# Kernel tuning notes

Hardware: AMD Instinct MI355X
Metric: run time of the kernel (lower is better)

Reference implementation:

```python
"""One inference step (DEPTH = 2 layers) of a hybrid streaming encoder trunk: HGRN2 + S5 parallel branches.

Per layer (pre-norm, plain residual adds):
  h = RMSNorm(x)
  [q, f, i, g | u | gh, gs] = h @ w_in                 (single combined input projection)
  o_h = HGRN2(q, f, i, g)        (8 heads, 128x128 matrix state, lower-bounded forget gate)
  o_s = GLU(GELU(S5(u)))         (64 channel groups of 16, one 64-dim complex diagonal state per group)
  x = x + (sigmoid(gh) * (o_h @ w_bh) + sigmoid(gs) * (o_s @ w_bs)) @ w_out
  x = x + SwiGLU(RMSNorm(x))
final RMSNorm.
Both mixers are per-frame causal recurrences (stricter than chunk-causal), so no positional scheme is used.

Inputs:
  x_prompt    (BATCH, SEQ, D_MODEL)          first SEQ frames of BATCH new streams (zero initial state)
  x_sample    (DEC_BATCH, DEC_SEQ, D_MODEL)  next DEC_SEQ frames of DEC_BATCH running streams
  state_hgrn  (DEPTH, DEC_BATCH, HGRN_HEADS, HGRN_DK, HGRN_DV)  HGRN2 matrix state after PAST_LEN frames
  state_s5_re (DEPTH, DEC_BATCH, S5_GROUPS, S5_STATE)           S5 state, real part
  state_s5_im (DEPTH, DEC_BATCH, S5_GROUPS, S5_STATE)           S5 state, imaginary part
  weights: per-layer arrays with a leading DEPTH axis, plus final_norm (D_MODEL,)
Returns the tuple
  (y_prompt (BATCH, SEQ, D_MODEL),
   y_sample (DEC_BATCH, DEC_SEQ, D_MODEL),
   new_hgrn_prompt  (DEPTH, BATCH, HGRN_HEADS, HGRN_DK, HGRN_DV),
   new_s5_re_prompt (DEPTH, BATCH, S5_GROUPS, S5_STATE),
   new_s5_im_prompt (DEPTH, BATCH, S5_GROUPS, S5_STATE),
   new_hgrn_sample  (DEPTH, DEC_BATCH, HGRN_HEADS, HGRN_DK, HGRN_DV),
   new_s5_re_sample (DEPTH, DEC_BATCH, S5_GROUPS, S5_STATE),
   new_s5_im_sample (DEPTH, DEC_BATCH, S5_GROUPS, S5_STATE))
"""
import jax
import jax.numpy as jnp
from jax import lax
import numpy as np

D_MODEL = 2048
BATCH = 1
SEQ = 16384
DEPTH = 2
DEC_BATCH = 32
DEC_SEQ = 32

CHUNK = 64
D_HGRN = D_MODEL // 2
HGRN_HEADS = 8
HGRN_DK = D_HGRN // HGRN_HEADS
HGRN_DV = D_HGRN // HGRN_HEADS
D_S5 = D_MODEL // 2
S5_GROUP = 16
S5_GROUPS = D_S5 // S5_GROUP
S5_STATE = 64
D_FF = -(-8 * D_MODEL // (3 * 256)) * 256
IN_COLS = 4 * D_HGRN + D_S5 + 2 * D_MODEL
SPLITS = (D_HGRN, 2 * D_HGRN, 3 * D_HGRN, 4 * D_HGRN, 4 * D_HGRN + D_S5, 4 * D_HGRN + D_S5 + D_MODEL)
EPS = 1e-6
DT_MIN = 1e-3
DT_MAX = 1e-1


def rmsnorm(x, w):
    xf = x.astype(jnp.float32)
    xf = xf * lax.rsqrt(jnp.mean(xf * xf, axis=-1, keepdims=True) + EPS)
    return (xf * w.astype(jnp.float32)).astype(x.dtype)


def hgrn_lower_bounds(lb_logits):
    p = jax.nn.softmax(lb_logits.astype(jnp.float32), axis=0)
    cs = jnp.cumsum(p, axis=0)
    return cs - cs[:1]


def hgrn2_chunk(q, k, v, logf, s0):
    c = q.shape[1]
    b = jnp.cumsum(logf, axis=1)
    o_inter = jnp.einsum('bthk,bhkv->bthv', q * jnp.exp(b), s0)
    causal = jnp.tril(jnp.ones((c, c), dtype=bool))
    diff = b[:, :, None] - b[:, None, :]
    decay = jnp.exp(jnp.where(causal[None, :, :, None, None], diff, -jnp.inf))
    scores = jnp.einsum('bthk,bshk,btshk->btsh', q, k, decay)
    o = o_inter + jnp.einsum('btsh,bshv->bthv', scores, v)
    b_last = b[:, -1]
    s_new = jnp.exp(b_last)[..., None] * s0 + jnp.einsum('bshk,bshv->bhkv', k * jnp.exp(b_last[:, None] - b), v)
    return o, s_new


def hgrn2_recurrence(q, k, v, logf, s0):
    bsz, t = q.shape[0], q.shape[1]
    if t <= CHUNK:
        return hgrn2_chunk(q, k, v, logf, s0)
    n = t // CHUNK

    def to_blocks(a):
        return jnp.moveaxis(a.reshape((bsz, n, CHUNK) + a.shape[2:]), 1, 0)

    def step(s, xs):
        qc, kc, vc, fc = xs
        o, s = hgrn2_chunk(qc, kc, vc, fc, s)
        return s, o

    s_fin, o = lax.scan(step, s0, (to_blocks(q), to_blocks(k), to_blocks(v), to_blocks(logf)))
    o = jnp.moveaxis(o, 0, 1).reshape((bsz, t) + o.shape[3:])
    return o, s_fin


def hgrn2_branch(q_lin, f_lin, i_lin, g_lin, lb, gain, s0):
    f32 = jnp.float32
    bsz, t, _ = q_lin.shape
    shp_k = (bsz, t, HGRN_HEADS, HGRN_DK)
    shp_v = (bsz, t, HGRN_HEADS, HGRN_DV)
    z = f_lin.astype(f32)
    logf = jnp.logaddexp(jnp.log(lb), jnp.log1p(-lb) + jax.nn.log_sigmoid(z))
    k = (1.0 - lb) * jax.nn.sigmoid(-z)
    q = q_lin.astype(f32).reshape(shp_k)
    v = jax.nn.silu(i_lin.astype(f32)).reshape(shp_v)
    o, s_new = hgrn2_recurrence(q, k.reshape(shp_k), v, logf.reshape(shp_k), s0.astype(f32))
    o = o * lax.rsqrt(jnp.mean(o * o, axis=-1, keepdims=True) + EPS)
    o = o.reshape(bsz, t, D_HGRN) * gain.astype(f32) * jax.nn.silu(g_lin.astype(f32))
    return o.astype(q_lin.dtype), s_new


def _linear_combine(left, right):
    a_l, b_l = left
    a_r, b_r = right
    return (a_r * a_l, a_r * b_l + b_r)


def s5_branch(u, s_re0, s_im0, a_log_neg_re, a_im, log_dt, b_re, b_im, c_re, c_im, d_skip, w_glu, b_glu):
    f32 = jnp.float32
    bsz, t, _ = u.shape
    uf = u.astype(f32)
    ug = uf.reshape(bsz, t, S5_GROUPS, S5_GROUP)
    lam = lax.complex(-jnp.exp(a_log_neg_re.astype(f32)), a_im.astype(f32))
    dt = jnp.exp(log_dt.astype(f32))[:, None]
    lam_bar = jnp.exp(lam * dt)
    zoh = (lam_bar - 1.0) / lam
    b_bar = zoh[..., None] * lax.complex(b_re.astype(f32), b_im.astype(f32))
    bu = lax.complex(jnp.einsum('gnp,btgp->btgn', b_bar.real, ug),
                     jnp.einsum('gnp,btgp->btgn', b_bar.imag, ug))
    s0 = lax.complex(s_re0.astype(f32), s_im0.astype(f32))
    bu = bu.at[:, 0].add(lam_bar * s0)
    a = jnp.broadcast_to(lam_bar, bu.shape)
    _, xs = lax.associative_scan(_linear_combine, (a, bu), axis=1)
    y = (jnp.einsum('gpn,btgn->btgp', c_re.astype(f32), xs.real)
         - jnp.einsum('gpn,btgn->btgp', c_im.astype(f32), xs.imag))
    y = y.reshape(bsz, t, D_S5) + d_skip.astype(f32) * uf
    y = jax.nn.gelu(y)
    y = y * jax.nn.sigmoid(y @ w_glu.astype(f32) + b_glu.astype(f32))
    s_last = xs[:, -1]
    return y.astype(u.dtype), jnp.real(s_last), jnp.imag(s_last)


def layer(x, s_h, s_re, s_im, lb, norm1, w_in, hgrn_norm, w_bh, a_log_neg_re, a_im, log_dt,
          b_re, b_im, c_re, c_im, d_skip, w_glu, b_glu, w_bs, w_out, norm2, w_gate_up, w_down):
    h = rmsnorm(x, norm1)
    q, f, i, g, u, gh, gs = jnp.split(h @ w_in, SPLITS, axis=-1)
    o_h, s_h_new = hgrn2_branch(q, f, i, g, lb, hgrn_norm, s_h)
    o_s, s_re_new, s_im_new = s5_branch(u, s_re, s_im, a_log_neg_re, a_im, log_dt, b_re, b_im,
                                        c_re, c_im, d_skip, w_glu, b_glu)
    mix = jax.nn.sigmoid(gh) * (o_h @ w_bh) + jax.nn.sigmoid(gs) * (o_s @ w_bs)
    x = x + mix @ w_out
    ga, up = jnp.split(rmsnorm(x, norm2) @ w_gate_up, 2, axis=-1)
    x = x + (jax.nn.silu(ga) * up) @ w_down
    return x, s_h_new, s_re_new, s_im_new


def setup_inputs(seed: int = 0) -> dict:
    key = jax.random.key(seed)
    ks = jax.random.split(key, 26)
    f32 = jnp.float32

    def nrm(k, shape, scale):
        return jax.random.normal(k, shape, f32) * scale

    L, D, G, N, P = DEPTH, D_MODEL, S5_GROUPS, S5_STATE, S5_GROUP
    n_idx = jnp.arange(N, dtype=f32)
    return {
        'x_prompt': nrm(ks[0], (BATCH, SEQ, D), 1.0),
        'x_sample': nrm(ks[1], (DEC_BATCH, DEC_SEQ, D), 1.0),
        'state_hgrn': nrm(ks[2], (L, DEC_BATCH, HGRN_HEADS, HGRN_DK, HGRN_DV), 0.5),
        'state_s5_re': nrm(ks[3], (L, DEC_BATCH, G, N), 0.1),
        'state_s5_im': nrm(ks[4], (L, DEC_BATCH, G, N), 0.1),
        'lb_logits': nrm(ks[5], (L, D_HGRN), 0.5),
        'norm1': 1.0 + nrm(ks[6], (L, D), 0.02),
        'w_in': nrm(ks[7], (L, D, IN_COLS), D ** -0.5),
        'hgrn_norm': 1.0 + nrm(ks[8], (L, D_HGRN), 0.02),
        'w_bh': nrm(ks[9], (L, D_HGRN, D), D_HGRN ** -0.5),
        's5_a_log_neg_re': np.float32(np.log(0.5)) + nrm(ks[10], (L, G, N), 0.02),
        's5_a_im': np.float32(np.pi) * n_idx + nrm(ks[11], (L, G, N), 0.02),
        's5_log_dt': jax.random.uniform(ks[12], (L, G), f32, float(np.log(DT_MIN)), float(np.log(DT_MAX))),
        's5_b_re': nrm(ks[13], (L, G, N, P), (2 * P) ** -0.5),
        's5_b_im': nrm(ks[14], (L, G, N, P), (2 * P) ** -0.5),
        's5_c_re': nrm(ks[15], (L, G, P, N), 0.5),
        's5_c_im': nrm(ks[16], (L, G, P, N), 0.5),
        's5_d': nrm(ks[17], (L, D_S5), 1.0),
        'w_glu': nrm(ks[18], (L, D_S5, D_S5), D_S5 ** -0.5),
        'b_glu': nrm(ks[19], (L, D_S5), 0.02),
        'w_bs': nrm(ks[20], (L, D_S5, D), D_S5 ** -0.5),
        'w_out': nrm(ks[21], (L, D, D), D ** -0.5),
        'norm2': 1.0 + nrm(ks[22], (L, D), 0.02),
        'w_gate_up': nrm(ks[23], (L, D, 2 * D_FF), D ** -0.5),
        'w_down': nrm(ks[24], (L, D_FF, D), D_FF ** -0.5),
        'final_norm': 1.0 + nrm(ks[25], (D,), 0.02),
    }


def reference(x_prompt, x_sample, state_hgrn, state_s5_re, state_s5_im, lb_logits, norm1, w_in,
              hgrn_norm, w_bh, s5_a_log_neg_re, s5_a_im, s5_log_dt, s5_b_re, s5_b_im, s5_c_re, s5_c_im,
              s5_d, w_glu, b_glu, w_bs, w_out, norm2, w_gate_up, w_down, final_norm):
    f32 = jnp.float32
    lbs = hgrn_lower_bounds(lb_logits)

    def trunk(x, s_h, s_re, s_im):
        new_h, new_re, new_im = [], [], []
        for l in range(DEPTH):
            x, sh_l, sre_l, sim_l = layer(
                x, s_h[l], s_re[l], s_im[l], lbs[l], norm1[l], w_in[l], hgrn_norm[l], w_bh[l],
                s5_a_log_neg_re[l], s5_a_im[l], s5_log_dt[l], s5_b_re[l], s5_b_im[l], s5_c_re[l],
                s5_c_im[l], s5_d[l], w_glu[l], b_glu[l], w_bs[l], w_out[l], norm2[l], w_gate_up[l], w_down[l])
            new_h.append(sh_l)
            new_re.append(sre_l)
            new_im.append(sim_l)
        return rmsnorm(x, final_norm), jnp.stack(new_h), jnp.stack(new_re), jnp.stack(new_im)

    bp = x_prompt.shape[0]
    zero_h = jnp.zeros((DEPTH, bp, HGRN_HEADS, HGRN_DK, HGRN_DV), f32)
    zero_s = jnp.zeros((DEPTH, bp, S5_GROUPS, S5_STATE), f32)
    y_prompt, hgrn_p, s5_re_p, s5_im_p = trunk(x_prompt, zero_h, zero_s, zero_s)
    y_sample, hgrn_s, s5_re_s, s5_im_s = trunk(x_sample, state_hgrn, state_s5_re, state_s5_im)
    return (y_prompt, y_sample, hgrn_p, s5_re_p, s5_im_p, hgrn_s, s5_re_s, s5_im_s)
```

## Files before the change

kernel.hip:

```cpp
#include <hip/hip_runtime.h>
#include <hip/hip_cooperative_groups.h>
#include <cstdio>
namespace cg = cooperative_groups;

#ifndef COOP
#define COOP 1
#endif

#define LAS __attribute__((address_space(3)))
#define DI __device__ __forceinline__
typedef unsigned short bf16_t;
typedef short bf16x8 __attribute__((ext_vector_type(8)));
typedef short bf16x4 __attribute__((ext_vector_type(4)));
typedef float f32x4 __attribute__((ext_vector_type(4)));
typedef float f32x2 __attribute__((ext_vector_type(2)));
typedef unsigned u32x4 __attribute__((ext_vector_type(4)));
typedef unsigned u32x2 __attribute__((ext_vector_type(2)));
typedef __bf16 bfv2 __attribute__((ext_vector_type(2)));

constexpr int TP = 16384, TS = 1024, T = TP + TS, DM = 2048, DH = 1024, NHEAD = 8, NG = 64, DFF = 5632, INC = 9216;
constexpr int C_Q = 0, C_I = 2048, C_G = 3072, C_U = 4096, C_GH = 5120, C_GS = 7168;
constexpr int HSEG = 512, NHSEG = TP / HSEG;
constexpr int SSEG = 256, NSSEG = TP / SSEG;
constexpr size_t O_Y = 0, O_HP = (size_t)T * DM, O_SRP = O_HP + 262144, O_SIP = O_SRP + 8192, O_HS = O_SIP + 8192, O_SRS = O_HS + 8388608, O_SIS = O_SRS + 262144;
constexpr size_t WS_WIN = 0, WS_WGLU = WS_WIN + (size_t)INC * DM * 2, WS_WBH = WS_WGLU + (size_t)DH * DH * 2, WS_WBS = WS_WBH + (size_t)DM * DH * 2,
                 WS_WOUT = WS_WBS + (size_t)DM * DH * 2, WS_WGU = WS_WOUT + (size_t)DM * DM * 2, WS_WDN = WS_WGU + (size_t)2 * DFF * DM * 2,
                 WS_HB = WS_WDN + (size_t)DM * DFF * 2, WS_OH = WS_HB, WS_YS = WS_HB + (size_t)T * DH * 2,
                 WS_P = WS_HB + (size_t)T * DM * 2, WS_HID = WS_P,
                 WS_FZ = WS_P + (size_t)T * INC * 2, WS_MIX = WS_FZ,
                 WS_OS = WS_FZ + (size_t)T * DH * 4,
                 WS_SEG = WS_OS + (size_t)T * DH * 2, WS_DSEG = WS_SEG + (size_t)NHSEG * 8 * 16384 * 4,
                 WS_S5E = WS_DSEG + (size_t)NHSEG * 8 * 128 * 4,
                 WS_LAMB = WS_S5E + (size_t)NSSEG * 64 * 128 * 4, WS_LAML = WS_LAMB + 64 * 128 * 4, WS_BMT = WS_LAML + 64 * 128 * 4, WS_CMT = WS_BMT + 64 * 128 * 16 * 2,
                 WS_BAR = WS_CMT + 64 * 16 * 128 * 2, WS_PART = WS_BAR + 4096, WS_END = WS_PART + (size_t)32 * 8 * 65536 * 4;
constexpr int LDS_BYTES = 131072;
constexpr int NPH_LAYER = 11, NPHASES = 2 * NPH_LAYER + 1;

struct Params { const float* in[26]; float* out; unsigned char* ws; };
struct Ctx { int tid, bid, nb; };

DI float bf2f(bf16_t b) { return __uint_as_float(((unsigned)b) << 16); }
DI unsigned pk2(float lo, float hi) { f32x2 v = {lo, hi}; bfv2 b = __builtin_convertvector(v, bfv2); return __builtin_bit_cast(unsigned, b); }
DI bf16_t f2bf(float f) { return (bf16_t)(pk2(f, 0.f) & 0xffffu); }
DI float sigmoidf_(float v) { return __builtin_amdgcn_rcpf(1.0f + __expf(-v)); }
DI float wave_sum(float v) {
#pragma unroll
    for (int o = 1; o < 64; o <<= 1) v += __shfl_xor(v, o);
    return v;
}
DI void lds_fence() { asm volatile("s_waitcnt lgkmcnt(0)" ::: "memory"); }
DI size_t blk(size_t row, int col, int ncols) { return ((row >> 8) * (size_t)(ncols >> 6) + (size_t)(col >> 6)) * 16384 + (row & 255) * 64 + (col & 63); }
DI void lds_barrier() { asm volatile("s_waitcnt lgkmcnt(0)" ::: "memory"); __builtin_amdgcn_s_barrier(); asm volatile("" ::: "memory"); }
DI bf16x8 mk8(bf16x4 a, bf16x4 b) { bf16x8 r; r[0] = a[0]; r[1] = a[1]; r[2] = a[2]; r[3] = a[3]; r[4] = b[0]; r[5] = b[1]; r[6] = b[2]; r[7] = b[3]; return r; }
DI bf16x8 mk8u(unsigned a, unsigned b, unsigned c, unsigned d) { u32x4 v = {a, b, c, d}; return __builtin_bit_cast(bf16x8, v); }
#define MFMA16(a, b, c) __builtin_amdgcn_mfma_f32_16x16x32_bf16((a), (b), (c), 0, 0, 0)

namespace pg8 {
constexpr int BM = 256, BK = 64, HALF = 128, HTB = HALF * BK * 2, STAGE_BYTES = 8 * HTB, NXCD = 8, WGM = 8;
DI int lds_byte(int r, int c) { const int st = (r >> 4) * 2 + (c >> 5), rr = r & 15, cc = c & 31, ob = rr * 64 + cc * 2; return st * 1024 + (ob ^ (((ob >> 9) & 1) << 5)); }
DI void stage_rc(int b, int& R, int& C) { const int st = b / 1024, sb = b % 1024, swz = sb ^ (((sb >> 9) & 1) << 5); R = (st >> 1) * 16 + swz / 64; C = (st & 1) * 32 + (swz % 64) / 2; }
DI int perm32(int rho) { const int n = rho >> 4, i = rho & 15; return 8 * (i >> 2) + 4 * n + (i & 3); }
struct Unit { int pm, pn, kt0, ntk, kp, slot; };
struct Gemm { const bf16_t* A; const bf16_t* Bt; int M, N, K; };
DI void map_unit(int wgid, int nM, int nN, int nwg, int& pm, int& pn) {
    { const int q = nwg / NXCD, r = nwg % NXCD, xcd = wgid % NXCD, off = wgid / NXCD; wgid = (xcd < r ? xcd * (q + 1) : r * (q + 1) + (xcd - r) * q) + off; }
    const int nig = WGM * nN, gid = wgid / nig, fm = gid * WGM, gsz = (nM - fm) < WGM ? (nM - fm) : WGM;
    pm = fm + ((wgid % nig) % gsz); pn = (wgid % nig) / gsz;
}
struct StaticOrder {
    int nM, nN, nwg, G, c, nt, nsplit, nfull;
    DI void init(int M, int N, int K, int G_, int c_, int nsplit_) { nM = M / BM; nN = N / BM; nwg = nM * nN; G = G_; c = c_; nt = K / BK; nsplit = nsplit_; nfull = nsplit_ ? (nwg / G_) * G_ : nwg; }
    DI bool next(int i, Unit& u) const {
        const long L = (long)i * G + c; int uidx;
        if (L < nfull) { uidx = (int)L; u.kp = -1; u.slot = 0; u.kt0 = 0; u.ntk = nt; }
        else { const long q = L - nfull; if (q >= (long)(nwg - nfull) * nsplit) return false;
            u.slot = (int)(q / nsplit); u.kp = (int)(q % nsplit); uidx = nfull + u.slot;
            const int base = (nt / nsplit) & ~1, half_extra = (nt - base * nsplit) >> 1;
            u.ntk = base + (u.kp < half_extra ? 2 : 0); u.kt0 = u.kp * base + 2 * (u.kp < half_extra ? u.kp : half_extra); }
        map_unit(uidx, nM, nN, nwg, u.pm, u.pn); return true;
    }
};
template <class Epi>
DI void gemm_phase(const Ctx cx, LAS unsigned char* lds, const Gemm g, const StaticOrder& S, const Epi& E) {
    const int tid = cx.tid, wid = __builtin_amdgcn_readfirstlane(tid >> 6), lane = tid & 63, wr = wid >> 2, wc = wid & 3, fr = lane & 15, fq = lane >> 4;
    const int K = g.K;
    unsigned voffA[2], voffB[2];
#pragma unroll
    for (int i = 0; i < 2; ++i) { int R, C; stage_rc(tid * 16 + i * 8192, R, C); const int Rb = Epi::PERM ? ((R & ~31) + perm32(R & 31)) : R;
        voffA[i] = (unsigned)(R * BK + C) * 2u; voffB[i] = (unsigned)(Rb * BK + C) * 2u; }
    const size_t kstep = (size_t)BM * BK * 2;
    const size_t hstep = (size_t)HALF * BK * 2;
    const size_t tstep = (size_t)(K / BK) * kstep;
    const unsigned ldsw = (unsigned)wid * 1024u;
    const int aoff = lds_byte(wr * 64 + fr, fq * 8), boff = lds_byte(wc * 32 + fr, fq * 8);
#define PG8_SA(b, h) (((b) * 2 + (h)) * HTB)
#define PG8_SB(b, h) ((4 + (b) * 2 + (h)) * HTB)
#define PG8_STAGE(bufoff, gbase, voff) do { _Pragma("unroll") for (int _i = 0; _i < 2; ++_i) \
        __builtin_amdgcn_global_load_lds((const unsigned*)((const char*)(gbase) + (voff)[_i]), (LAS unsigned*)(lds + (bufoff) + ldsw + _i * 8192), 16, 0, 0); } while (0)
#define PG8_LDA(dst, b, h) do { _Pragma("unroll") for (int m = 0; m < 4; ++m) _Pragma("unroll") for (int k = 0; k < 2; ++k) dst[m][k] = *(const LAS bf16x8*)(lds + PG8_SA(b, h) + aoff + m * 2048 + k * 1024); } while (0)
#define PG8_LDB(dst, b, h) do { _Pragma("unroll") for (int n = 0; n < 2; ++n) _Pragma("unroll") for (int k = 0; k < 2; ++k) dst[n][k] = *(const LAS bf16x8*)(lds + PG8_SB(b, h) + boff + n * 2048 + k * 1024); } while (0)
#define PG8_MMA(ai, bj, At, Bt) do { __builtin_amdgcn_s_setprio(1); _Pragma("unroll") for (int m = 0; m < 4; ++m) _Pragma("unroll") for (int n = 0; n < 2; ++n) _Pragma("unroll") for (int k = 0; k < 2; ++k) \
        acc[ai][bj][m][n] = __builtin_amdgcn_mfma_f32_16x16x32_bf16(Bt[n][k], At[m][k], acc[ai][bj][m][n], 0, 0, 0); __builtin_amdgcn_s_setprio(0); } while (0)
#define PG8_WAIT_V(n) asm volatile("s_waitcnt vmcnt(" #n ")" ::: "memory")
#define PG8_WAIT_L(n) asm volatile("s_waitcnt lgkmcnt(" #n ")" ::: "memory")
#define PG8_BAR __builtin_amdgcn_s_barrier()
#define PG8_SCHED __builtin_amdgcn_sched_barrier(0)
    Unit cur, nxt; int ui = 0;
    if (!S.next(0, cur)) return;
    f32x4 acc[2][2][4][2];
#pragma unroll
    for (int a = 0; a < 2; ++a)
#pragma unroll
        for (int b = 0; b < 2; ++b)
#pragma unroll
            for (int m = 0; m < 4; ++m)
#pragma unroll
                for (int n = 0; n < 2; ++n) acc[a][b][m][n] = (f32x4){0.f, 0.f, 0.f, 0.f};
    bf16x8 At[4][2], B0[2][2], B1[2][2];
    const char* cA = (const char*)g.A + (size_t)cur.pm * tstep + (size_t)cur.kt0 * kstep; const char* cB = (const char*)g.Bt + (size_t)cur.pn * tstep + (size_t)cur.kt0 * kstep;
    PG8_STAGE(PG8_SB(0, 0), cB, voffB); PG8_STAGE(PG8_SA(0, 0), cA, voffA); PG8_STAGE(PG8_SB(0, 1), cB + hstep, voffB); PG8_STAGE(PG8_SA(0, 1), cA + hstep, voffA);
    if (wr == 1) PG8_BAR;
    PG8_WAIT_V(4); PG8_BAR;
    PG8_STAGE(PG8_SB(1, 0), cB + kstep, voffB); PG8_STAGE(PG8_SA(1, 0), cA + kstep, voffA); PG8_STAGE(PG8_SB(1, 1), cB + hstep + kstep, voffB);
    PG8_WAIT_V(6); PG8_BAR;
    for (;;) {
        const bool has_next = S.next(ui + 1, nxt);
        const char* nA = has_next ? (const char*)g.A + (size_t)nxt.pm * tstep + (size_t)nxt.kt0 * kstep : cA; const char* nB = has_next ? (const char*)g.Bt + (size_t)nxt.pn * tstep + (size_t)nxt.kt0 * kstep : cB;
        const int nt = cur.ntk;
        for (int t = 0; t < nt; t += 2) {
            const bool last = (t == nt - 2);
            const char* a1 = cA + (size_t)(t + 1) * kstep;
            const char* a2 = last ? nA : cA + (size_t)(t + 2) * kstep; const char* b2 = last ? nB : cB + (size_t)(t + 2) * kstep;
            const char* a3 = a2 + kstep; const char* b3 = b2 + kstep;
            PG8_LDB(B0, 0, 0); PG8_SCHED; PG8_LDA(At, 0, 0); PG8_STAGE(PG8_SA(1, 1), a1 + hstep, voffA);
            PG8_WAIT_L(8); PG8_BAR; PG8_WAIT_L(0); PG8_MMA(0, 0, At, B0); PG8_BAR; PG8_SCHED;
            PG8_LDB(B1, 0, 1); PG8_STAGE(PG8_SB(0, 0), b2, voffB);
            PG8_BAR; PG8_WAIT_L(0); PG8_MMA(0, 1, At, B1); PG8_BAR;
            PG8_LDA(At, 0, 1); PG8_STAGE(PG8_SA(0, 0), a2, voffA);
            PG8_BAR; PG8_WAIT_L(0); PG8_MMA(1, 0, At, B0); PG8_BAR; PG8_SCHED;
            PG8_STAGE(PG8_SB(0, 1), b2 + hstep, voffB);
            PG8_WAIT_V(6); PG8_BAR; PG8_MMA(1, 1, At, B1); PG8_BAR;
            PG8_LDB(B0, 1, 0); PG8_SCHED; PG8_LDA(At, 1, 0); PG8_STAGE(PG8_SA(0, 1), a2 + hstep, voffA);
            PG8_WAIT_L(8); PG8_BAR; PG8_WAIT_L(0); PG8_MMA(0, 0, At, B0); PG8_BAR; PG8_SCHED;
            PG8_LDB(B1, 1, 1); PG8_STAGE(PG8_SB(1, 0), b3, voffB);
            PG8_BAR; PG8_WAIT_L(0); PG8_MMA(0, 1, At, B1); PG8_BAR;
// ... 14 lines not shown
                    for (int n = 0; n < 2; ++n) acc[a][b][m][n] = (f32x4){0.f, 0.f, 0.f, 0.f};
        cur = nxt; cA = nA; cB = nB; ++ui;
    }
    PG8_WAIT_V(0);
    if (wr == 0) PG8_BAR;
    PG8_BAR;
#undef PG8_SA
#undef PG8_SB
#undef PG8_STAGE
#undef PG8_LDA
#undef PG8_LDB
#undef PG8_MMA
#undef PG8_WAIT_V
#undef PG8_WAIT_L
#undef PG8_BAR
#undef PG8_SCHED
}
}
using pg8::Unit;
typedef const f32x4 (&AccRef)[2][2][4][2];

DI u32x4 pack8(f32x4 v0, f32x4 v1) { u32x4 w; w.x = pk2(v0[0], v0[1]); w.y = pk2(v0[2], v0[3]); w.z = pk2(v1[0], v1[1]); w.w = pk2(v1[2], v1[3]); return w; }
DI void unpack8(u32x4 w, f32x4& a, f32x4& b) {
    a[0] = __uint_as_float(w.x << 16); a[1] = __uint_as_float(w.x & 0xffff0000u); a[2] = __uint_as_float(w.y << 16); a[3] = __uint_as_float(w.y & 0xffff0000u);
    b[0] = __uint_as_float(w.z << 16); b[1] = __uint_as_float(w.z & 0xffff0000u); b[2] = __uint_as_float(w.w << 16); b[3] = __uint_as_float(w.w & 0xffff0000u);
}

struct EpiInproj {
    static constexpr bool PERM = true;
    bf16_t* P; float* fz;
    DI void operator()(AccRef acc, const Unit& u, int wr, int wc, int fr, int fq) const {
        const int row0 = u.pm * 256 + wr * 64 + fr, col0 = u.pn * 256 + wc * 32 + 8 * fq;
        const bool isf = (u.pn >= 4 && u.pn < 8);
#pragma unroll
        for (int ai = 0; ai < 2; ++ai)
#pragma unroll
            for (int m = 0; m < 4; ++m) { const size_t row = (size_t)(row0 + ai * 128 + m * 16);
#pragma unroll
                for (int bj = 0; bj < 2; ++bj) { const int c = col0 + bj * 128;
                    if (isf) { float* d = fz + row * DH + (c - 1024); *(f32x4*)d = acc[ai][bj][m][0]; *(f32x4*)(d + 4) = acc[ai][bj][m][1]; }
                    else *(u32x4*)(P + row * INC + c) = pack8(acc[ai][bj][m][0], acc[ai][bj][m][1]); } }
    }
};
struct EpiGlu {
    static constexpr bool PERM = true;
    const bf16_t* ys; bf16_t* os; const float* bias;
    DI void operator()(AccRef acc, const Unit& u, int wr, int wc, int fr, int fq) const {
        const int row0 = u.pm * 256 + wr * 64 + fr, col0 = u.pn * 256 + wc * 32 + 8 * fq;
#pragma unroll
        for (int bj = 0; bj < 2; ++bj) { const int c = col0 + bj * 128; const f32x4 b0 = *(const f32x4*)(bias + c), b1 = *(const f32x4*)(bias + c + 4);
#pragma unroll
            for (int ai = 0; ai < 2; ++ai)
#pragma unroll
                for (int m = 0; m < 4; ++m) { const size_t off = blk((size_t)(row0 + ai * 128 + m * 16), c, DH);
                    f32x4 y0, y1; unpack8(*(const u32x4*)(ys + off), y0, y1);
                    f32x4 v0 = acc[ai][bj][m][0] + b0, v1 = acc[ai][bj][m][1] + b1;
#pragma unroll
                    for (int j = 0; j < 4; ++j) { v0[j] = y0[j] * sigmoidf_(v0[j]); v1[j] = y1[j] * sigmoidf_(v1[j]); }
                    *(u32x4*)(os + off) = pack8(v0, v1); } }
    }
};
template <bool ADD> struct EpiMix {
    static constexpr bool PERM = true;
    const bf16_t* P; int gcol; bf16_t* mix;
    DI void operator()(AccRef acc, const Unit& u, int wr, int wc, int fr, int fq) const {
        const int row0 = u.pm * 256 + wr * 64 + fr, col0 = u.pn * 256 + wc * 32 + 8 * fq;
#pragma unroll
        for (int ai = 0; ai < 2; ++ai)
#pragma unroll
            for (int m = 0; m < 4; ++m) { const size_t row = (size_t)(row0 + ai * 128 + m * 16);
#pragma unroll
                for (int bj = 0; bj < 2; ++bj) { const int c = col0 + bj * 128;
                    f32x4 g0, g1; unpack8(*(const u32x4*)(P + row * INC + gcol + c), g0, g1);
                    f32x4 v0, v1;
#pragma unroll
                    for (int j = 0; j < 4; ++j) { v0[j] = sigmoidf_(g0[j]) * acc[ai][bj][m][0][j]; v1[j] = sigmoidf_(g1[j]) * acc[ai][bj][m][1][j]; }
                    const size_t mo = blk(row, c, DM);
                    if (ADD) { f32x4 p0, p1; unpack8(*(const u32x4*)(mix + mo), p0, p1); v0 += p0; v1 += p1; }
                    *(u32x4*)(mix + mo) = pack8(v0, v1); } }
    }
};
struct EpiResid {
    static constexpr bool PERM = false;
    const float* xp; const float* xs; float* xout; float* part;
    DI void operator()(AccRef acc, const Unit& u, int wr, int wc, int fr, int fq) const {
        if (u.kp >= 0) {
            float* slab = part + ((size_t)(u.slot * 8 + u.kp) << 16) + (size_t)(wr * 64 + fr) * 256 + wc * 32 + 4 * fq;
#pragma unroll
            for (int ai = 0; ai < 2; ++ai)
#pragma unroll
                for (int m = 0; m < 4; ++m)
#pragma unroll
                    for (int bj = 0; bj < 2; ++bj)
#pragma unroll
                        for (int n = 0; n < 2; ++n) *(f32x4*)(slab + (size_t)(ai * 128 + m * 16) * 256 + bj * 128 + n * 16) = acc[ai][bj][m][n];
            return; }
        const int row0 = u.pm * 256 + wr * 64 + fr, col0 = u.pn * 256 + wc * 32 + 4 * fq;
#pragma unroll
        for (int ai = 0; ai < 2; ++ai)
#pragma unroll
            for (int m = 0; m < 4; ++m) { const int row = row0 + ai * 128 + m * 16;
                const float* src = (row < TP) ? xp + (size_t)row * DM : xs + (size_t)(row - TP) * DM; float* dst = xout + (size_t)row * DM;
#pragma unroll
                for (int bj = 0; bj < 2; ++bj)
#pragma unroll
                    for (int n = 0; n < 2; ++n) { const int c = col0 + bj * 128 + n * 16; *(f32x4*)(dst + c) = *(const f32x4*)(src + c) + acc[ai][bj][m][n]; } }
    }
};
struct EpiSwiglu {
    static constexpr bool PERM = true;
    bf16_t* hid;
    DI void operator()(AccRef acc, const Unit& u, int wr, int wc, int fr, int fq) const {
        const int row0 = u.pm * 256 + wr * 64 + fr, col0 = u.pn * 128 + wc * 32 + 8 * fq;
#pragma unroll
        for (int ai = 0; ai < 2; ++ai)
#pragma unroll
            for (int m = 0; m < 4; ++m) { const size_t row = (size_t)(row0 + ai * 128 + m * 16);
                f32x4 v0, v1;
#pragma unroll
                for (int j = 0; j < 4; ++j) { const float a = acc[ai][0][m][0][j], b = acc[ai][0][m][1][j];
                    v0[j] = a * sigmoidf_(a) * acc[ai][1][m][0][j]; v1[j] = b * sigmoidf_(b) * acc[ai][1][m][1][j]; }
                *(u32x4*)(hid + blk(row, col0, DFF)) = pack8(v0, v1); }
    }
};

DI void transpose_item(const float* W, int K, int N, bf16_t* WT, int kb, int n0, int dst_row0, LAS float* scr, int lane) {
    const int k0 = 64 * kb;
    float wv[32];
#pragma unroll
    for (int i = 0; i < 32; ++i) wv[i] = W[(size_t)(k0 + 2 * i + (lane >> 5)) * N + n0 + (lane & 31)];
#pragma unroll
    for (int i = 0; i < 32; ++i) scr[(2 * i + (lane >> 5)) * 33 + (lane & 31)] = wv[i];
    __syncthreads();
    const int c = lane & 7;
#pragma unroll
    for (int j = 0; j < 4; ++j) { const int n = (lane >> 3) + 8 * j; const LAS float* s = scr + (8 * c) * 33 + n;
        u32x4 o; o.x = pk2(s[0 * 33], s[1 * 33]); o.y = pk2(s[2 * 33], s[3 * 33]); o.z = pk2(s[4 * 33], s[5 * 33]); o.w = pk2(s[6 * 33], s[7 * 33]);
        *(u32x4*)(WT + blk((size_t)(dst_row0 + n), k0 + 8 * c, K)) = o; }
    __syncthreads();
}
DI void phase_convert(const Ctx cx, const Params& p, int l, LAS unsigned char* lds) {
    const int tid = cx.tid, lane = tid & 63, w = tid >> 6;
    LAS float* scr = (LAS float*)(lds + w * 16384);
    const int gw = cx.bid * 8 + w, NGW = cx.nb * 8;
    constexpr int I_IN = (DM / 64) * (INC / 32), I_GLU = (DH / 64) * (DH / 32), I_BH = (DH / 64) * (DM / 32), I_OUT = (DM / 64) * (DM / 32), I_GU = (DM / 64) * (2 * DFF / 32), I_DN = (DFF / 64) * (DM / 32);
    constexpr int NITEMS = I_IN + I_GLU + 2 * I_BH + I_OUT + I_GU + I_DN;
    for (int it = gw; it < NITEMS; it += NGW) {
        int r = it;
        if (r < I_IN) { const int nb = INC / 32; transpose_item(p.in[7] + (size_t)l * DM * INC, DM, INC, (bf16_t*)(p.ws + WS_WIN), r / nb, 32 * (r % nb), 32 * (r % nb), scr, lane); continue; } r -= I_IN;
        if (r < I_GLU) { const int nb = DH / 32; transpose_item(p.in[18] + (size_t)l * DH * DH, DH, DH, (bf16_t*)(p.ws + WS_WGLU), r / nb, 32 * (r % nb), 32 * (r % nb), scr, lane); continue; } r -= I_GLU;
        if (r < I_BH) { const int nb = DM / 32; transpose_item(p.in[9] + (size_t)l * DH * DM, DH, DM, (bf16_t*)(p.ws + WS_WBH), r / nb, 32 * (r % nb), 32 * (r % nb), scr, lane); continue; } r -= I_BH;
        if (r < I_BH) { const int nb = DM / 32; transpose_item(p.in[20] + (size_t)l * DH * DM, DH, DM, (bf16_t*)(p.ws + WS_WBS), r / nb, 32 * (r % nb), 32 * (r % nb), scr, lane); continue; } r -= I_BH;
        if (r < I_OUT) { const int nb = DM / 32; transpose_item(p.in[21] + (size_t)l * DM * DM, DM, DM, (bf16_t*)(p.ws + WS_WOUT), r / nb, 32 * (r % nb), 32 * (r % nb), scr, lane); continue; } r -= I_OUT;
        if (r < I_GU) { const int nb = 2 * DFF / 32; const int n0 = 32 * (r % nb); const int jn = n0 < DFF ? n0 : n0 - DFF; const int dst = 256 * (jn / 128) + (n0 < DFF ? 0 : 128) + (jn % 128);
            transpose_item(p.in[23] + (size_t)l * DM * 2 * DFF, DM, 2 * DFF, (bf16_t*)(p.ws + WS_WGU), r / nb, n0, dst, scr, lane); continue; } r -= I_GU;
        { const int nb = DM / 32; transpose_item(p.in[24] + (size_t)l * DFF * DM, DFF, DM, (bf16_t*)(p.ws + WS_WDN), r / nb, 32 * (r % nb), 32 * (r % nb), scr, lane); }
    }
    const int gt = cx.bid * 512 + tid;
    if (gt < 4096) {
        const int g = gt >> 6, n = gt & 63;
        const float alr = p.in[10][l * 4096 + gt], aim = p.in[11][l * 4096 + gt], dt = expf(p.in[12][l * 64 + g]);
        const float lr = -expf(alr), li = aim, ar = lr * dt, ai = li * dt;
        const float er = expf(ar), cr = cosf(ai), sr = sinf(ai), sh = sinf(0.5f * ai);
        const float lbr = er * cr, lbi = er * sr;
        const float nr = expm1f(ar) * cr - 2.0f * sh * sh, ni = lbi;
        const float den = lr * lr + li * li, zr = (nr * lr + ni * li) / den, zi = (ni * lr - nr * li) / den;
        bf16_t* BmT = (bf16_t*)(p.ws + WS_BMT) + (size_t)g * 128 * 16; bf16_t* CmT = (bf16_t*)(p.ws + WS_CMT) + (size_t)g * 16 * 128;
        const float* bre = p.in[13] + ((size_t)(l * 64 + g) * 64 + n) * 16; const float* bim = p.in[14] + ((size_t)(l * 64 + g) * 64 + n) * 16;
#pragma unroll
        for (int q = 0; q < 16; ++q) { const float br = bre[q], bi = bim[q]; BmT[n * 16 + q] = f2bf(zr * br - zi * bi); BmT[(64 + n) * 16 + q] = f2bf(zr * bi + zi * br); }
        const float* cre = p.in[15] + (size_t)(l * 64 + g) * 16 * 64 + n; const float* cim = p.in[16] + (size_t)(l * 64 + g) * 16 * 64 + n;
#pragma unroll
        for (int q = 0; q < 16; ++q) { CmT[q * 128 + n] = f2bf(cre[q * 64]); CmT[q * 128 + 64 + n] = f2bf(-cim[q * 64]); }
        float* lamb = (float*)(p.ws + WS_LAMB) + g * 128; float* laml = (float*)(p.ws + WS_LAML) + g * 128;
        lamb[n] = lbr; lamb[64 + n] = lbi;
        float pr = lbr, pi = lbi;
#pragma unroll
        for (int s = 0; s < 8; ++s) { const float t = pr * pr - pi * pi; pi = 2.0f * pr * pi; pr = t; }
        laml[n] = pr; laml[64 + n] = pi;
    }
}
template <bool TO_BF16, bool FIX> DI void phase_rmsnorm(const Ctx cx, const float* xp, const float* xs, const float* w, bf16_t* ob, float* of,
                                                         const float* part, const float* bp, const float* bs, float* xfix, LAS unsigned char* lds) {
    const int lane = cx.tid & 63, gw = cx.bid * 8 + (cx.tid >> 6), NGW = cx.nb * 8;
    LAS unsigned char* smap = lds;
    if (FIX) {
        for (int i = cx.tid; i < 68 * 8; i += 512) smap[i] = 0;
        __syncthreads();
        if (cx.tid < 32 && cx.nb == 256) { int pm, pn; pg8::map_unit(512 + cx.tid, T / 256, DM / 256, (T / 256) * (DM / 256), pm, pn); smap[pm * 8 + pn] = (unsigned char)(cx.tid + 1); }
        __syncthreads();
    }
    for (int row = gw; row < T; row += NGW) {
        const float* src = (row < TP) ? xp + (size_t)row * DM : xs + (size_t)(row - TP) * DM;
        f32x4 v[8]; float s = 0.f;
#pragma unroll
        for (int j = 0; j < 8; ++j) v[j] = ((const f32x4*)src)[lane + 64 * j];
        if (FIX) {
            const float* bsrc = (row < TP) ? bp + (size_t)row * DM : bs + (size_t)(row - TP) * DM;
#pragma unroll
            for (int j = 0; j < 8; ++j) { const int sj = smap[(row >> 8) * 8 + j];
                if (sj) { f32x4 a = ((const f32x4*)bsrc)[lane + 64 * j]; const float* pp = part + ((size_t)((sj - 1) * 8) << 16) + (size_t)(row & 255) * 256 + 4 * lane;
#pragma unroll
                    for (int kp = 0; kp < 8; ++kp) a += *(const f32x4*)(pp + ((size_t)kp << 16));
                    v[j] = a; ((f32x4*)(xfix + (size_t)row * DM))[lane + 64 * j] = a; } }
        }
#pragma unroll
        for (int j = 0; j < 8; ++j) s += (v[j][0] * v[j][0] + v[j][1] * v[j][1]) + (v[j][2] * v[j][2] + v[j][3] * v[j][3]);
        const float r = 1.0f / sqrtf(wave_sum(s) * (1.0f / DM) + 1e-6f);
#pragma unroll
        for (int j = 0; j < 8; ++j) { const f32x4 wv = ((const f32x4*)w)[lane + 64 * j]; const f32x4 o = v[j] * r * wv;
            if (TO_BF16) { u32x2 q; q.x = pk2(o[0], o[1]); q.y = pk2(o[2], o[3]); *(u32x2*)(ob + blk((size_t)row, 4 * (lane + 64 * j), DM)) = q; }
            else ((f32x4*)(of + (size_t)row * DM))[lane + 64 * j] = o; }
    }
}

template <bool OUT>
DI void hgrn_item(const Ctx cx, const Params& p, int l, int h, int row0, int nmacro, int nsub, const float* Sinit, float* Sout, float* Dout, LAS unsigned char* lds) {
    const int tid = cx.tid, lane = tid & 63, w = tid >> 6, l15 = lane & 15, quad = lane >> 4;
    LAS bf16_t* qt = (LAS bf16_t*)lds;
    LAS bf16_t* kt = qt + 64 * 136;
    LAS bf16_t* keT = kt + 64 * 136;
    LAS bf16_t* vT = keT + 128 * 72;
    LAS float* Dl = (LAS float*)(vT + 128 * 72);
    LAS float* Ll = Dl + 512;
    LAS float* ob = Ll + 512;
    const bf16_t* P = (const bf16_t*)(p.ws + WS_P);
    const float* fz = (const float*)(p.ws + WS_FZ);
    bf16_t* oh = (bf16_t*)(p.ws + WS_OH);
    f32x4 S[8];
#pragma unroll
    for (int i = 0; i < 8; ++i)
#pragma unroll
        for (int r = 0; r < 4; ++r) S[i][r] = Sinit ? Sinit[(size_t)(16 * i + quad * 4 + r) * 128 + 16 * w + l15] : 0.f;
    const int sj = tid >> 7, sc = tid & 127, scol = h * 128 + sc;
    float lb = 0.f;
    if (l == 1) { const float l0 = p.in[5][scol], l1 = p.in[5][DH + scol]; lb = 1.0f / (1.0f + expf(l0 - l1)); }
    const float oml = 1.0f - lb;
    float totlog = 0.f;
    float zc[16]; bf16_t qc[16], ic[16];
    if (sj < nsub) {
#pragma unroll
        for (int i = 0; i < 16; ++i) { const size_t r = (size_t)row0 + 16 * sj + i; zc[i] = fz[r * DH + scol]; ic[i] = P[r * INC + C_I + scol]; qc[i] = OUT ? P[r * INC + C_Q + scol] : (bf16_t)0; }
    }
    for (int mc = 0; mc < nmacro; ++mc) {
        lds_barrier();
        if (sj < nsub) {
            float bl[16], kv[16]; float run = 0.f;
#pragma unroll
            for (int i = 0; i < 16; ++i) {
                const float z = zc[i];
                const float e = __expf(-fabsf(z)), rc = 1.0f / (1.0f + e);
                const float lsig = fminf(z, 0.f) - __logf(1.0f + e);
                const float sig = z >= 0.f ? rc : e * rc, nsig = z >= 0.f ? e * rc : rc;
                const float lf = (l == 0) ? lsig : __logf(lb + oml * sig);
                kv[i] = oml * nsig; run += lf; bl[i] = run;
            }
            unsigned kp[8], vp[8];
#pragma unroll
            for (int i = 0; i < 16; i += 2) {
                float ke[2], vv[2];
#pragma unroll
                for (int d = 0; d < 2; ++d) {
                    const float iv = bf2f(ic[i + d]);
                    if (OUT) { const float q = bf2f(qc[i + d]);
// ... 16 lines not shown
        if (tid < 128) { for (int j = 0; j < nsub; ++j) totlog += Ll[j * 128 + tid]; }
#pragma unroll 1
        for (int j = 0; j < nsub; ++j) {
            const bf16x4 v4 = *(const LAS bf16x4*)(vT + (16 * w + l15) * 72 + 16 * j + quad * 4);
            const bf16x8 vB = mk8(v4, (bf16x4){0, 0, 0, 0});
            if (OUT) {
                f32x4 oacc = {0.f, 0.f, 0.f, 0.f};
#pragma unroll
                for (int kk = 0; kk < 4; ++kk) {
                    const bf16x8 bS = mk8u(pk2(S[2 * kk][0], S[2 * kk][1]), pk2(S[2 * kk][2], S[2 * kk][3]), pk2(S[2 * kk + 1][0], S[2 * kk + 1][1]), pk2(S[2 * kk + 1][2], S[2 * kk + 1][3]));
                    const bf16x4 a0 = *(const LAS bf16x4*)(qt + (16 * j + l15) * 136 + 32 * kk + quad * 4);
                    const bf16x4 a1 = *(const LAS bf16x4*)(qt + (16 * j + l15) * 136 + 32 * kk + 16 + quad * 4);
                    oacc = MFMA16(mk8(a0, a1), bS, oacc);
                }
                f32x4 pt = {0.f, 0.f, 0.f, 0.f};
#pragma unroll
                for (int kk = 0; kk < 4; ++kk) {
                    const bf16x8 aK = *(const LAS bf16x8*)(kt + (16 * j + l15) * 136 + 32 * kk + quad * 8);
                    const bf16x8 bQ = *(const LAS bf16x8*)(qt + (16 * j + l15) * 136 + 32 * kk + quad * 8);
                    pt = MFMA16(aK, bQ, pt);
                }
#pragma unroll
                for (int r = 0; r < 4; ++r) if (quad * 4 + r > l15) pt[r] = 0.f;
                const bf16x8 aP = mk8u(pk2(pt[0], pt[1]), pk2(pt[2], pt[3]), 0u, 0u);
                oacc = MFMA16(aP, vB, oacc);
#pragma unroll
                for (int r = 0; r < 4; ++r) ob[(16 * j + quad * 4 + r) * 132 + 16 * w + l15] = oacc[r];
            }
#pragma unroll
            for (int i = 0; i < 8; ++i) {
                const f32x4 d = *(const LAS f32x4*)(Dl + j * 128 + 16 * i + quad * 4);
                const bf16x4 k4 = *(const LAS bf16x4*)(keT + (16 * i + l15) * 72 + 16 * j + quad * 4);
                S[i] = MFMA16(mk8(k4, (bf16x4){0, 0, 0, 0}), vB, S[i] * d);
            }
        }
        if (OUT) {
            lds_barrier();
            const int t = tid >> 3, c8 = tid & 7;
            if (t < nsub * 16) {
                f32x4 ov[4]; float s = 0.f;
#pragma unroll
                for (int q = 0; q < 4; ++q) { ov[q] = *(const LAS f32x4*)(ob + t * 132 + 16 * c8 + 4 * q); s += (ov[q][0] * ov[q][0] + ov[q][1] * ov[q][1]) + (ov[q][2] * ov[q][2] + ov[q][3] * ov[q][3]); }
                s += __shfl_xor(s, 1); s += __shfl_xor(s, 2); s += __shfl_xor(s, 4);
                const float rs = 1.0f / sqrtf(s * (1.0f / 128.0f) + 1e-6f);
                const size_t row = (size_t)row0 + (size_t)mc * 64 + t; const int colg = h * 128 + 16 * c8;
                const float* gn = p.in[8] + l * DH + colg;
#pragma unroll
                for (int hf = 0; hf < 2; ++hf) {
                    f32x4 g0, g1; unpack8(*(const u32x4*)(P + row * INC + C_G + colg + 8 * hf), g0, g1);
                    const f32x4 n0 = *(const f32x4*)(gn + 8 * hf), n1 = *(const f32x4*)(gn + 8 * hf + 4);
                    f32x4 r0, r1;
#pragma unroll
                    for (int q = 0; q < 4; ++q) { r0[q] = ov[2 * hf][q] * rs * n0[q] * g0[q] * sigmoidf_(g0[q]); r1[q] = ov[2 * hf + 1][q] * rs * n1[q] * g1[q] * sigmoidf_(g1[q]); }
                    *(u32x4*)(oh + blk(row, colg + 8 * hf, DH)) = pack8(r0, r1);
                }
            }
        }
    }
    if (Sout) {
#pragma unroll
        for (int i = 0; i < 8; ++i)
#pragma unroll
            for (int r = 0; r < 4; ++r) Sout[(size_t)(16 * i + quad * 4 + r) * 128 + 16 * w + l15] = S[i][r];
    }
    if (Dout && tid < 128) Dout[tid] = __expf(totlog);
}

template <bool OUT>
DI void s5_task(const Ctx cx, const Params& p, int l, int g, int row0, int ntiles, float& xr, float& xi, LAS unsigned char* wl) {
    const int lane = cx.tid & 63, l15 = lane & 15, quad = lane >> 4;
    const bf16_t* P = (const bf16_t*)(p.ws + WS_P);
    const bf16_t* BmT = (const bf16_t*)(p.ws + WS_BMT) + (size_t)g * 128 * 16; const bf16_t* CmT = (const bf16_t*)(p.ws + WS_CMT) + (size_t)g * 16 * 128;
    const float* lamb = (const float*)(p.ws + WS_LAMB) + g * 128;
    bf16_t* ys = (bf16_t*)(p.ws + WS_YS);
    const float lam_r = lamb[lane], lam_i = lamb[64 + lane];
    const bf16x8 zero8 = {0, 0, 0, 0, 0, 0, 0, 0};
    bf16x8 bB[8], bC[4];
#pragma unroll
    for (int t = 0; t < 8; ++t) bB[t] = quad < 2 ? *(const bf16x8*)(BmT + (16 * t + l15) * 16 + quad * 8) : zero8;
#pragma unroll
    for (int kk = 0; kk < 4; ++kk) bC[kk] = OUT ? *(const bf16x8*)(CmT + l15 * 128 + 32 * kk + quad * 8) : zero8;
    const float dsk = p.in[17][l * DH + g * 16 + l15];
    LAS float* bu = (LAS float*)wl;
    LAS bf16_t* xs = (LAS bf16_t*)(wl + 8448);
    const bf16_t* pu = P + (size_t)row0 * INC + C_U + g * 16;
    bf16x8 aUn = quad < 2 ? *(const bf16x8*)(pu + (size_t)l15 * INC + quad * 8) : zero8;
    bf16_t uvn[4];
#pragma unroll
    for (int r = 0; r < 4; ++r) uvn[r] = OUT ? pu[(size_t)(quad * 4 + r) * INC + l15] : (bf16_t)0;
#pragma unroll 1
    for (int t0 = 0; t0 < ntiles; ++t0) {
        const size_t rowb = (size_t)row0 + 16 * t0;
        const bf16x8 aU = aUn; bf16_t uvc[4];
#pragma unroll
        for (int r = 0; r < 4; ++r) uvc[r] = uvn[r];
        if (t0 + 1 < ntiles) {
            const bf16_t* pn = pu + (size_t)(16 * (t0 + 1)) * INC;
            aUn = quad < 2 ? *(const bf16x8*)(pn + (size_t)l15 * INC + quad * 8) : zero8;
            if (OUT) {
#pragma unroll
                for (int r = 0; r < 4; ++r) uvn[r] = pn[(size_t)(quad * 4 + r) * INC + l15]; }
        }
#pragma unroll
        for (int t = 0; t < 8; ++t) { const f32x4 c = MFMA16(aU, bB[t], ((f32x4){0.f, 0.f, 0.f, 0.f}));
#pragma unroll
            for (int r = 0; r < 4; ++r) bu[(quad * 4 + r) * 132 + 16 * t + l15] = c[r]; }
        __syncthreads();
#pragma unroll
        for (int t = 0; t < 16; ++t) { const float re = bu[t * 132 + lane], im = bu[t * 132 + 64 + lane];
            const float nr = lam_r * xr - lam_i * xi + re, ni = lam_r * xi + lam_i * xr + im; xr = nr; xi = ni;
            if (OUT) { xs[t * 136 + lane] = f2bf(xr); xs[t * 136 + 64 + lane] = f2bf(xi); } }
        __syncthreads();
        if (OUT) {
            f32x4 y = {0.f, 0.f, 0.f, 0.f};
#pragma unroll
            for (int kk = 0; kk < 4; ++kk) { const bf16x8 aX = *(const LAS bf16x8*)(xs + l15 * 136 + 32 * kk + quad * 8); y = MFMA16(aX, bC[kk], y); }
#pragma unroll
            for (int r = 0; r < 4; ++r) { const size_t row = rowb + quad * 4 + r;
                const float uv = bf2f(uvc[r]);
                const float v = y[r] + dsk * uv;
                const float a = 0.7978845608028654f * (v + 0.044715f * v * v * v);
                const float th = 1.0f - 2.0f * __builtin_amdgcn_rcpf(1.0f + __expf(2.0f * a));
                ys[blk(row, g * 16 + l15, DH)] = f2bf(0.5f * v * (1.0f + th)); }
            __syncthreads();
        }
    }
}

DI void run_phase(const Ctx cx, const Params& p, int ph, LAS unsigned char* lds) {
    const int l = ph / NPH_LAYER, k = ph % NPH_LAYER;
    const int tid = cx.tid, w = tid >> 6, lane = tid & 63, bid = cx.bid, nb = cx.nb;
    float* xres = p.out + O_Y;
    pg8::StaticOrder S;
    const float* part = (const float*)(p.ws + WS_PART);
    if (ph == 2 * NPH_LAYER) { phase_rmsnorm<false, true>(cx, xres, xres + (size_t)TP * DM, p.in[25], nullptr, xres, part, xres, xres + (size_t)TP * DM, xres, lds); return; }
    switch (k) {
    case 0: {
        phase_convert(cx, p, l, lds);
        const float* xa = l == 0 ? p.in[0] : xres; const float* xb = l == 0 ? p.in[1] : xres + (size_t)TP * DM;
        if (l == 0) phase_rmsnorm<true, false>(cx, xa, xb, p.in[6], (bf16_t*)(p.ws + WS_HB), nullptr, nullptr, nullptr, nullptr, nullptr, lds);
        else phase_rmsnorm<true, true>(cx, xa, xb, p.in[6] + DM, (bf16_t*)(p.ws + WS_HB), nullptr, part, xa, xb, xres, lds);
    } break;
    case 1: {
        S.init(T, INC, DM, nb, bid, 0);
        pg8::gemm_phase(cx, lds, pg8::Gemm{(const bf16_t*)(p.ws + WS_HB), (const bf16_t*)(p.ws + WS_WIN), T, INC, DM}, S, EpiInproj{(bf16_t*)(p.ws + WS_P), (float*)(p.ws + WS_FZ)});
    } break;
    case 2: {
        float* seg = (float*)(p.ws + WS_SEG); float* dseg = (float*)(p.ws + WS_DSEG);
        for (int it = bid; it < NHSEG * 8; it += nb) { const int sg = it >> 3, h = it & 7;
            hgrn_item<false>(cx, p, l, h, sg * HSEG, HSEG / 64, 4, nullptr, seg + (size_t)it * 16384, dseg + it * 128, lds); }
        __syncthreads();
        float* E = (float*)(p.ws + WS_S5E);
        for (int tk = bid * 8 + w; tk < (NSSEG - 1) * 64; tk += nb * 8) { const int sg = tk >> 6, g = tk & 63;
            float xr = 0.f, xi = 0.f; s5_task<false>(cx, p, l, g, sg * SSEG, SSEG / 16, xr, xi, lds + w * 12800);
            E[(size_t)tk * 128 + lane] = xr; E[(size_t)tk * 128 + 64 + lane] = xi; }
    } break;
    case 3: {
        float* seg = (float*)(p.ws + WS_SEG); const float* dseg = (const float*)(p.ws + WS_DSEG);
        for (int e = bid * 512 + tid; e < 8 * 16384; e += nb * 512) { const int h = e >> 14, rem = e & 16383, dk = rem >> 7;
            float Sv = 0.f; float Lv[NHSEG], Dv[NHSEG];
#pragma unroll
            for (int sg = 0; sg < NHSEG; ++sg) { Lv[sg] = seg[(size_t)(sg * 8 + h) * 16384 + rem]; Dv[sg] = dseg[(sg * 8 + h) * 128 + dk]; }
#pragma unroll
            for (int sg = 0; sg < NHSEG; ++sg) { seg[(size_t)(sg * 8 + h) * 16384 + rem] = Sv; Sv = Dv[sg] * Sv + Lv[sg]; }
            p.out[O_HP + (size_t)l * 131072 + e] = Sv; }
    } break;
    case 4: {
        float* seg = (float*)(p.ws + WS_SEG);
#ifndef HREP
#define HREP 1
#endif
#ifndef SREP
#define SREP 1
#endif
        for (int rep = 0; rep < HREP; ++rep)
        for (int it = bid; it < NHSEG * 8 + 32 * 8; it += nb) {
// ... 106 lines not shown
```

Before: 5.710 ms.

## Switch GEMM operands from blocked tiles to row-major and store split-K partials in bf16

Removes the 256x64 blocked tile layout (blk) for the bf16 activation and weight buffers and uses plain row-major addressing everywhere, with the GEMM staging offsets and k/half/tile strides rewritten to match. It also stores the split-K partial sums of the residual GEMM as bf16 instead of fp32, halving that scratch traffic, and unpacks them in the RMSNorm fix-up. Row-major loads make each tile fetch strided rather than contiguous, which may hurt global_load_lds efficiency. The bf16 partials lose accumulation precision.

```diff
diff --git a/kernel.hip b/kernel.hip
--- a/kernel.hip
+++ b/kernel.hip
@@ -49,7 +49,6 @@
     return v;
 }
 DI void lds_fence() { asm volatile("s_waitcnt lgkmcnt(0)" ::: "memory"); }
-DI size_t blk(size_t row, int col, int ncols) { return ((row >> 8) * (size_t)(ncols >> 6) + (size_t)(col >> 6)) * 16384 + (row & 255) * 64 + (col & 63); }
 DI void lds_barrier() { asm volatile("s_waitcnt lgkmcnt(0)" ::: "memory"); __builtin_amdgcn_s_barrier(); asm volatile("" ::: "memory"); }
 DI bf16x8 mk8(bf16x4 a, bf16x4 b) { bf16x8 r; r[0] = a[0]; r[1] = a[1]; r[2] = a[2]; r[3] = a[3]; r[4] = b[0]; r[5] = b[1]; r[6] = b[2]; r[7] = b[3]; return r; }
 DI bf16x8 mk8u(unsigned a, unsigned b, unsigned c, unsigned d) { u32x4 v = {a, b, c, d}; return __builtin_bit_cast(bf16x8, v); }
@@ -87,10 +86,10 @@
     unsigned voffA[2], voffB[2];
 #pragma unroll
     for (int i = 0; i < 2; ++i) { int R, C; stage_rc(tid * 16 + i * 8192, R, C); const int Rb = Epi::PERM ? ((R & ~31) + perm32(R & 31)) : R;
-        voffA[i] = (unsigned)(R * BK + C) * 2u; voffB[i] = (unsigned)(Rb * BK + C) * 2u; }
-    const size_t kstep = (size_t)BM * BK * 2;
-    const size_t hstep = (size_t)HALF * BK * 2;
-    const size_t tstep = (size_t)(K / BK) * kstep;
+        voffA[i] = (unsigned)(R * K + C) * 2u; voffB[i] = (unsigned)(Rb * K + C) * 2u; }
+    const size_t kstep = (size_t)(BK * 2);
+    const size_t hstep = (size_t)HALF * K * 2;
+    const size_t tstep = 2 * hstep;
     const unsigned ldsw = (unsigned)wid * 1024u;
     const int aoff = lds_byte(wr * 64 + fr, fq * 8), boff = lds_byte(wc * 32 + fr, fq * 8);
 #define PG8_SA(b, h) (((b) * 2 + (h)) * HTB)
@@ -211,7 +210,7 @@
 #pragma unroll
             for (int ai = 0; ai < 2; ++ai)
 #pragma unroll
-                for (int m = 0; m < 4; ++m) { const size_t off = blk((size_t)(row0 + ai * 128 + m * 16), c, DH);
+                for (int m = 0; m < 4; ++m) { const size_t off = (size_t)(row0 + ai * 128 + m * 16) * DH + c;
                     f32x4 y0, y1; unpack8(*(const u32x4*)(ys + off), y0, y1);
                     f32x4 v0 = acc[ai][bj][m][0] + b0, v1 = acc[ai][bj][m][1] + b1;
 #pragma unroll
@@ -234,9 +233,8 @@
                     f32x4 v0, v1;
 #pragma unroll
                     for (int j = 0; j < 4; ++j) { v0[j] = sigmoidf_(g0[j]) * acc[ai][bj][m][0][j]; v1[j] = sigmoidf_(g1[j]) * acc[ai][bj][m][1][j]; }
-                    const size_t mo = blk(row, c, DM);
-                    if (ADD) { f32x4 p0, p1; unpack8(*(const u32x4*)(mix + mo), p0, p1); v0 += p0; v1 += p1; }
-                    *(u32x4*)(mix + mo) = pack8(v0, v1); } }
+                    if (ADD) { f32x4 p0, p1; unpack8(*(const u32x4*)(mix + row * DM + c), p0, p1); v0 += p0; v1 += p1; }
+                    *(u32x4*)(mix + row * DM + c) = pack8(v0, v1); } }
     }
 };
 struct EpiResid {
@@ -244,7 +242,7 @@
     const float* xp; const float* xs; float* xout; float* part;
     DI void operator()(AccRef acc, const Unit& u, int wr, int wc, int fr, int fq) const {
         if (u.kp >= 0) {
-            float* slab = part + ((size_t)(u.slot * 8 + u.kp) << 16) + (size_t)(wr * 64 + fr) * 256 + wc * 32 + 4 * fq;
+            bf16_t* slab = (bf16_t*)part + ((size_t)(u.slot * 8 + u.kp) << 16) + (size_t)(wr * 64 + fr) * 256 + wc * 32 + 4 * fq;
 #pragma unroll
             for (int ai = 0; ai < 2; ++ai)
 #pragma unroll
@@ -252,7 +250,8 @@
 #pragma unroll
                     for (int bj = 0; bj < 2; ++bj)
 #pragma unroll
-                        for (int n = 0; n < 2; ++n) *(f32x4*)(slab + (size_t)(ai * 128 + m * 16) * 256 + bj * 128 + n * 16) = acc[ai][bj][m][n];
+                        for (int n = 0; n < 2; ++n) { const f32x4 a = acc[ai][bj][m][n]; u32x2 q; q.x = pk2(a[0], a[1]); q.y = pk2(a[2], a[3]);
+                            *(u32x2*)(slab + (size_t)(ai * 128 + m * 16) * 256 + bj * 128 + n * 16) = q; }
             return; }
         const int row0 = u.pm * 256 + wr * 64 + fr, col0 = u.pn * 256 + wc * 32 + 4 * fq;
 #pragma unroll
@@ -279,7 +278,7 @@
 #pragma unroll
                 for (int j = 0; j < 4; ++j) { const float a = acc[ai][0][m][0][j], b = acc[ai][0][m][1][j];
                     v0[j] = a * sigmoidf_(a) * acc[ai][1][m][0][j]; v1[j] = b * sigmoidf_(b) * acc[ai][1][m][1][j]; }
-                *(u32x4*)(hid + blk(row, col0, DFF)) = pack8(v0, v1); }
+                *(u32x4*)(hid + row * DFF + col0) = pack8(v0, v1); }
     }
 };
 
@@ -295,7 +294,7 @@
 #pragma unroll
     for (int j = 0; j < 4; ++j) { const int n = (lane >> 3) + 8 * j; const LAS float* s = scr + (8 * c) * 33 + n;
         u32x4 o; o.x = pk2(s[0 * 33], s[1 * 33]); o.y = pk2(s[2 * 33], s[3 * 33]); o.z = pk2(s[4 * 33], s[5 * 33]); o.w = pk2(s[6 * 33], s[7 * 33]);
-        *(u32x4*)(WT + blk((size_t)(dst_row0 + n), k0 + 8 * c, K)) = o; }
+        *(u32x4*)(WT + (size_t)(dst_row0 + n) * K + k0 + 8 * c) = o; }
     __syncthreads();
 }
 DI void phase_convert(const Ctx cx, const Params& p, int l, LAS unsigned char* lds) {
@@ -358,9 +357,10 @@
             const float* bsrc = (row < TP) ? bp + (size_t)row * DM : bs + (size_t)(row - TP) * DM;
 #pragma unroll
             for (int j = 0; j < 8; ++j) { const int sj = smap[(row >> 8) * 8 + j];
-                if (sj) { f32x4 a = ((const f32x4*)bsrc)[lane + 64 * j]; const float* pp = part + ((size_t)((sj - 1) * 8) << 16) + (size_t)(row & 255) * 256 + 4 * lane;
-#pragma unroll
-                    for (int kp = 0; kp < 8; ++kp) a += *(const f32x4*)(pp + ((size_t)kp << 16));
+                if (sj) { f32x4 a = ((const f32x4*)bsrc)[lane + 64 * j]; const bf16_t* pp = (const bf16_t*)part + ((size_t)((sj - 1) * 8) << 16) + (size_t)(row & 255) * 256 + 4 * lane;
+#pragma unroll
+                    for (int kp = 0; kp < 8; ++kp) { const u32x2 q = *(const u32x2*)(pp + ((size_t)kp << 16));
+                        a[0] += __uint_as_float(q.x << 16); a[1] += __uint_as_float(q.x & 0xffff0000u); a[2] += __uint_as_float(q.y << 16); a[3] += __uint_as_float(q.y & 0xffff0000u); }
                     v[j] = a; ((f32x4*)(xfix + (size_t)row * DM))[lane + 64 * j] = a; } }
         }
 #pragma unroll
@@ -368,7 +368,7 @@
         const float r = 1.0f / sqrtf(wave_sum(s) * (1.0f / DM) + 1e-6f);
 #pragma unroll
         for (int j = 0; j < 8; ++j) { const f32x4 wv = ((const f32x4*)w)[lane + 64 * j]; const f32x4 o = v[j] * r * wv;
-            if (TO_BF16) { u32x2 q; q.x = pk2(o[0], o[1]); q.y = pk2(o[2], o[3]); *(u32x2*)(ob + blk((size_t)row, 4 * (lane + 64 * j), DM)) = q; }
+            if (TO_BF16) { u32x2 q; q.x = pk2(o[0], o[1]); q.y = pk2(o[2], o[3]); ((u32x2*)(ob + (size_t)row * DM))[lane + 64 * j] = q; }
             else ((f32x4*)(of + (size_t)row * DM))[lane + 64 * j] = o; }
     }
 }
@@ -491,7 +491,7 @@
                     f32x4 r0, r1;
 #pragma unroll
                     for (int q = 0; q < 4; ++q) { r0[q] = ov[2 * hf][q] * rs * n0[q] * g0[q] * sigmoidf_(g0[q]); r1[q] = ov[2 * hf + 1][q] * rs * n1[q] * g1[q] * sigmoidf_(g1[q]); }
-                    *(u32x4*)(oh + blk(row, colg + 8 * hf, DH)) = pack8(r0, r1);
+                    *(u32x4*)(oh + row * DH + colg + 8 * hf) = pack8(r0, r1);
                 }
             }
         }
@@ -560,7 +560,7 @@
                 const float v = y[r] + dsk * uv;
                 const float a = 0.7978845608028654f * (v + 0.044715f * v * v * v);
                 const float th = 1.0f - 2.0f * __builtin_amdgcn_rcpf(1.0f + __expf(2.0f * a));
-                ys[blk(row, g * 16 + l15, DH)] = f2bf(0.5f * v * (1.0f + th)); }
+                ys[row * DH + g * 16 + l15] = f2bf(0.5f * v * (1.0f + th)); }
             __syncthreads();
         }
     }
```

After: 5.686 ms. No clear change (-0.4%).
